# Optimization experiments

Measured on AMD Instinct MI355X. Metric: run time of the kernel, lower is better.

## Reference

```python
"""Hybrid decoder trunk: two layers of parallel head-group token mixing (Hymba style) plus a squared-ReLU MLP.

Each layer:
  h   = RMSNorm(x)
  P   = h @ w_in      single combined input projection; its columns are partitioned into
        [conv B | conv C | conv h | ret q | ret k | ret v | ret gate | mla c_q | mla c_kv | mla k_rope]
  A   = B * dwconv3(C * h_conv)                       short gated causal convolution, 256 channels
  Rt  = swish(g) * GroupRMS(chunkwise retention)      4 heads, per-head decay gamma_h
  M   = multi-head latent attention (low-rank q / kv, decoupled rotary key, QK-norm), 8 heads
  x   = x + concat(A, Rt, M) @ w_out                  single output projection
  x   = x + relu(RMSNorm(x) @ w_mlp_in)^2 @ w_mlp_out
16 learned meta tokens are prepended before layer 1 (positions 0..15) and dropped at the end.

Inputs:  x (BATCH, SEQ, D_MODEL) float32 and per-layer parameters stacked on a leading DEPTH axis.
Output:  (BATCH, SEQ, D_MODEL).
"""
import math
import jax, jax.numpy as jnp
from jax import lax

D_MODEL = 1024
BATCH = 32
SEQ = 2048
DEPTH = 2

N_META = 16
CHUNK = 128
Q_BLOCK = 128
CONV_W = 256
CONV_K = 3
RET_HEADS = 4
RET_DK = 64
RET_DV = 64
MLA_HEADS = 8
MLA_NOPE = 64
MLA_ROPE = 32
MLA_V = 64
MLA_QK = MLA_NOPE + MLA_ROPE
Q_LORA = 256
KV_LORA = 128
MIX_OUT = CONV_W + RET_HEADS * RET_DV + MLA_HEADS * MLA_V
D_FF = 4 * D_MODEL
ROPE_BASE = 10000.0
NORM_EPS = 1e-6
IN_SIZES = (CONV_W, CONV_W, CONV_W,
            RET_HEADS * RET_DK, RET_HEADS * RET_DK, RET_HEADS * RET_DV, RET_HEADS * RET_DV,
            Q_LORA, KV_LORA, MLA_ROPE)
D_IN = sum(IN_SIZES)


def rms_norm(x, g):
    xf = x.astype(jnp.float32)
    y = xf * lax.rsqrt(jnp.mean(jnp.square(xf), axis=-1, keepdims=True) + NORM_EPS)
    return (y * g.astype(jnp.float32)).astype(x.dtype)


def rope_tables(n_pos, dim, dtype):
    inv = 1.0 / (ROPE_BASE ** (jnp.arange(0, dim, 2, dtype=jnp.float32) / dim))
    ang = jnp.arange(n_pos, dtype=jnp.float32)[:, None] * inv[None, :]
    return jnp.cos(ang).astype(dtype), jnp.sin(ang).astype(dtype)


def apply_rope(x, cos, sin):
    x1, x2 = jnp.split(x, 2, axis=-1)
    c = cos[None, :, None, :]
    s = sin[None, :, None, :]
    return jnp.concatenate([x1 * c - x2 * s, x2 * c + x1 * s], axis=-1)


def causal_dwconv(u, w):
    return lax.conv_general_dilated(
        u, w[:, None, :].astype(u.dtype), window_strides=(1,), padding=[(CONV_K - 1, 0)],
        dimension_numbers=('NWC', 'WIO', 'NWC'), feature_group_count=u.shape[-1])


def chunkwise_retention(q, k, v):
    B, T, H, dk = q.shape
    dv = v.shape[-1]
    pad = CHUNK - N_META
    f32 = jnp.float32
    padw = ((0, 0), (pad, 0), (0, 0), (0, 0))
    qp = jnp.pad(q.astype(f32), padw)
    kp = jnp.pad(k.astype(f32), padw)
    vp = jnp.pad(v.astype(f32), padw)
    n = (T + pad) // CHUNK

    def to_chunks(a):
        return a.reshape(B, n, CHUNK, H, a.shape[-1]).transpose(1, 0, 3, 2, 4)

    log_g = jnp.log1p(-jnp.exp2(-5.0 - jnp.arange(H, dtype=f32)))
    idx = jnp.arange(CHUNK, dtype=f32)
    diff = idx[:, None] - idx[None, :]
    decay = jnp.where(diff >= 0, jnp.exp(jnp.maximum(diff, 0.0)[None] * log_g[:, None, None]), 0.0)
    xi = jnp.exp((idx[None, :] + 1.0) * log_g[:, None])[..., None]
    zeta = jnp.exp((CHUNK - 1.0 - idx[None, :]) * log_g[:, None])[..., None]
    chunk_decay = jnp.exp(CHUNK * log_g)[:, None, None]

    def step(state, xs):
        qc, kc, vc = xs
        scores = jnp.einsum('bhid,bhjd->bhij', qc, kc) * decay
        inner = jnp.einsum('bhij,bhje->bhie', scores, vc)
        cross = jnp.einsum('bhid,bhde->bhie', qc, state) * xi
        new_state = chunk_decay * state + jnp.einsum('bhjd,bhje->bhde', kc * zeta, vc)
        return new_state, inner + cross

    state0 = jnp.zeros((B, H, dk, dv), f32)
    _, out = lax.scan(step, state0, (to_chunks(qp), to_chunks(kp), to_chunks(vp)))
    out = out.transpose(1, 0, 3, 2, 4).reshape(B, n * CHUNK, H, dv)[:, pad:]
    return out.astype(q.dtype)


def block_causal_attention(q, k, v):
    T = q.shape[1]
    scale = 1.0 / math.sqrt(q.shape[-1])
    bounds = [(0, N_META)] + [(s, min(s + Q_BLOCK, T)) for s in range(N_META, T, Q_BLOCK)]
    outs = []
    for s, e in bounds:
        qb, kb, vb = q[:, s:e], k[:, :e], v[:, :e]
        logits = jnp.einsum('bqhd,bkhd->bhqk', qb, kb).astype(jnp.float32) * scale
        mask = jnp.arange(e)[None, :] <= jnp.arange(s, e)[:, None]
        p = jax.nn.softmax(jnp.where(mask, logits, -jnp.inf), axis=-1).astype(vb.dtype)
        outs.append(jnp.einsum('bhqk,bkhd->bqhd', p, vb))
    return jnp.concatenate(outs, axis=1)


def hybrid_layer(x, cos_r, sin_r, cos_m, sin_m, attn_norm_g, w_in, conv_w, ret_gn_g,
                 q_norm_g, w_uq, kv_norm_g, w_ukv, q_head_norm_g, k_head_norm_g, w_out,
                 mlp_norm_g, w_mlp_in, w_mlp_out):
    B, T, _ = x.shape
    h = rms_norm(x, attn_norm_g)
    proj = h @ w_in
    offs = []
    acc = 0
    for sz in IN_SIZES[:-1]:
        acc += sz
        offs.append(acc)
    cb, cc, ch, rq, rk, rv, rg, cq, ckv, kr = jnp.split(proj, offs, axis=-1)

    y_conv = cb * causal_dwconv(cc * ch, conv_w)

    q_r = apply_rope(rq.reshape(B, T, RET_HEADS, RET_DK), cos_r, sin_r)
    k_r = apply_rope(rk.reshape(B, T, RET_HEADS, RET_DK), cos_r, sin_r) * (RET_DK ** -0.5)
    v_r = rv.reshape(B, T, RET_HEADS, RET_DV)
    o_r = rms_norm(chunkwise_retention(q_r, k_r, v_r), ret_gn_g)
    y_ret = jax.nn.silu(rg) * o_r.reshape(B, T, RET_HEADS * RET_DV)

    q_m = (rms_norm(cq, q_norm_g) @ w_uq).reshape(B, T, MLA_HEADS, MLA_QK)
    kv = (rms_norm(ckv, kv_norm_g) @ w_ukv).reshape(B, T, MLA_HEADS, MLA_NOPE + MLA_V)
    k_nope, v_m = kv[..., :MLA_NOPE], kv[..., MLA_NOPE:]
    k_rope = jnp.broadcast_to(kr[:, :, None, :], (B, T, MLA_HEADS, MLA_ROPE))
    k_m = jnp.concatenate([k_nope, k_rope], axis=-1)
    q_m = rms_norm(q_m, q_head_norm_g)
    k_m = rms_norm(k_m, k_head_norm_g)
    q_m = jnp.concatenate([q_m[..., :MLA_NOPE], apply_rope(q_m[..., MLA_NOPE:], cos_m, sin_m)], axis=-1)
    k_m = jnp.concatenate([k_m[..., :MLA_NOPE], apply_rope(k_m[..., MLA_NOPE:], cos_m, sin_m)], axis=-1)
    y_mla = block_causal_attention(q_m, k_m, v_m).reshape(B, T, MLA_HEADS * MLA_V)

    x = x + jnp.concatenate([y_conv, y_ret, y_mla], axis=-1) @ w_out

    u = rms_norm(x, mlp_norm_g) @ w_mlp_in
    return x + jnp.square(jax.nn.relu(u)) @ w_mlp_out


def setup_inputs(seed: int = 0) -> dict:
    key = jax.random.key(seed)
    ks = jax.random.split(key, 16)
    nrm = jax.random.normal

    def gain(k, shape):
        return 1.0 + 0.02 * nrm(k, shape, jnp.float32)

    return {
        "x": nrm(ks[0], (BATCH, SEQ, D_MODEL), jnp.float32),
        "meta_tokens": nrm(ks[1], (N_META, D_MODEL), jnp.float32),
        "attn_norm_g": gain(ks[2], (DEPTH, D_MODEL)),
        "w_in": nrm(ks[3], (DEPTH, D_MODEL, D_IN), jnp.float32) * D_MODEL ** -0.5,
        "conv_w": nrm(ks[4], (DEPTH, CONV_K, CONV_W), jnp.float32) * CONV_K ** -0.5,
        "ret_gn_g": gain(ks[5], (DEPTH, RET_HEADS, RET_DV)),
        "q_norm_g": gain(ks[6], (DEPTH, Q_LORA)),
        "w_uq": nrm(ks[7], (DEPTH, Q_LORA, MLA_HEADS * MLA_QK), jnp.float32) * Q_LORA ** -0.5,
        "kv_norm_g": gain(ks[8], (DEPTH, KV_LORA)),
        "w_ukv": nrm(ks[9], (DEPTH, KV_LORA, MLA_HEADS * (MLA_NOPE + MLA_V)), jnp.float32) * KV_LORA ** -0.5,
        "q_head_norm_g": gain(ks[10], (DEPTH, MLA_QK)),
        "k_head_norm_g": gain(ks[11], (DEPTH, MLA_QK)),
        "w_out": nrm(ks[12], (DEPTH, MIX_OUT, D_MODEL), jnp.float32) * MIX_OUT ** -0.5,
        "mlp_norm_g": gain(ks[13], (DEPTH, D_MODEL)),
        "w_mlp_in": nrm(ks[14], (DEPTH, D_MODEL, D_FF), jnp.float32) * D_MODEL ** -0.5,
        "w_mlp_out": nrm(ks[15], (DEPTH, D_FF, D_MODEL), jnp.float32) * D_FF ** -0.5,
    }


def reference(x, meta_tokens, attn_norm_g, w_in, conv_w, ret_gn_g, q_norm_g, w_uq, kv_norm_g,
              w_ukv, q_head_norm_g, k_head_norm_g, w_out, mlp_norm_g, w_mlp_in, w_mlp_out):
    B = x.shape[0]
    meta = jnp.broadcast_to(meta_tokens.astype(x.dtype)[None], (B, N_META, D_MODEL))
    h = jnp.concatenate([meta, x], axis=1)
    T = h.shape[1]
    cos_r, sin_r = rope_tables(T, RET_DK, h.dtype)
    cos_m, sin_m = rope_tables(T, MLA_ROPE, h.dtype)
    for l in range(DEPTH):
        h = hybrid_layer(h, cos_r, sin_r, cos_m, sin_m, attn_norm_g[l], w_in[l], conv_w[l],
                         ret_gn_g[l], q_norm_g[l], w_uq[l], kv_norm_g[l], w_ukv[l],
                         q_head_norm_g[l], k_head_norm_g[l], w_out[l], mlp_norm_g[l],
                         w_mlp_in[l], w_mlp_out[l])
    return h[:, N_META:]
```

## Files before the change

### kernel.hip

```cpp
#include <hip/hip_runtime.h>
#include <hip/hip_cooperative_groups.h>
#include <cstdio>
#include <cstdint>
#include <cmath>
namespace cg = cooperative_groups;
#ifndef MK_MULTI
#define MK_MULTI 0
#endif
namespace pg8 {
#define PG8_LAS __attribute__((address_space(3)))
typedef unsigned short bf16_t;
typedef short bf16x8 __attribute__((ext_vector_type(8)));
typedef float f32x4 __attribute__((ext_vector_type(4)));
typedef unsigned u32x4 __attribute__((ext_vector_type(4)));
typedef unsigned u32x2 __attribute__((ext_vector_type(2)));
constexpr int BM = 256, BK = 64, HALF = 128, HTB = HALF * BK * 2  , STAGE_BYTES = 8 * HTB, NXCD = 8, WGM = 8;

__host__ __device__ __forceinline__ int lds_byte(int r, int c) { const int st = (r >> 4) * 2 + (c >> 5), rr = r & 15, cc = c & 31, ob = rr * 64 + cc * 2; return st * 1024 + (ob ^ (((ob >> 9) & 1) << 5)); }
__host__ __device__ __forceinline__ void stage_rc(int b, int& R, int& C) { const int st = b / 1024, sb = b % 1024, swz = sb ^ (((sb >> 9) & 1) << 5); R = (st >> 1) * 16 + swz / 64; C = (st & 1) * 32 + (swz % 64) / 2; }
__host__ __device__ __forceinline__ int perm32(int rho) { const int n = rho >> 4, i = rho & 15; return 8 * (i >> 2) + 4 * n + (i & 3); }

__device__ __forceinline__ int opaque_tid() { int t = threadIdx.x; asm volatile("" : "+v"(t)); return t; }
struct Unit { int pm, pn; };
struct Gemm { const bf16_t* A; const bf16_t* Bt; int M, N, K, lda; };
// ... 146 lines not shown
            const char* a3 = a2 + kstep; const char* b3 = b2 + kstep;
            if (last && has_next) S.a_ready(nxt);
            if constexpr (SP2) {
            PG8_LDB(B0, 0, 0); PG8_LDB(B1, 0, 1); PG8_SCHED; PG8_LDA(At, 0, 0); PG8_STAGE(PG8_SA(1, 1), a1 + hstepA, voffA);
            PG8_WAIT_V(8); PG8_WAIT_L(0); PG8_BAR; PG8_MMA(0, 0, At, B0); PG8_MMA(0, 1, At, B1); PG8_BAR; PG8_SCHED;
            PG8_LDA(At, 0, 1); PG8_STAGE(PG8_SB(0, 0), b2, voffB); PG8_STAGE(PG8_SB(0, 1), b2 + hstepB, voffB); PG8_STAGE(PG8_SA(0, 0), a2, voffA);
            PG8_WAIT_V(8); PG8_WAIT_L(0); PG8_BAR; PG8_MMA(1, 0, At, B0); PG8_MMA(1, 1, At, B1); PG8_BAR; PG8_SCHED;
            PG8_LDB(B0, 1, 0); PG8_LDB(B1, 1, 1); PG8_SCHED; PG8_LDA(At, 1, 0); PG8_STAGE(PG8_SA(0, 1), a2 + hstepA, voffA);
            PG8_WAIT_V(8); PG8_WAIT_L(0); PG8_BAR; PG8_MMA(0, 0, At, B0); PG8_MMA(0, 1, At, B1); PG8_BAR; PG8_SCHED;
            PG8_LDA(At, 1, 1); PG8_STAGE(PG8_SB(1, 0), b3, voffB); PG8_STAGE(PG8_SB(1, 1), b3 + hstepB, voffB); PG8_STAGE(PG8_SA(1, 0), a3, voffA);
            PG8_WAIT_V(8); PG8_WAIT_L(0); PG8_BAR; PG8_MMA(1, 0, At, B0); PG8_MMA(1, 1, At, B1); PG8_BAR; PG8_SCHED;
            } else {
            PG8_LDB(B0, 0, 0); PG8_SCHED; PG8_LDA(At, 0, 0); PG8_STAGE(PG8_SA(1, 1), a1 + hstepA, voffA);
            PG8_WAIT_L(8); PG8_BAR; PG8_WAIT_L(0); PG8_MMA(0, 0, At, B0); PG8_BAR; PG8_SCHED;
            PG8_LDB(B1, 0, 1); PG8_STAGE(PG8_SB(0, 0), b2, voffB);
            PG8_BAR; PG8_WAIT_L(0); PG8_MMA(0, 1, At, B1); PG8_BAR;
            PG8_LDA(At, 0, 1); PG8_STAGE(PG8_SA(0, 0), a2, voffA);
            PG8_BAR; PG8_WAIT_L(0); PG8_MMA(1, 0, At, B0); PG8_BAR; PG8_SCHED;
            PG8_STAGE(PG8_SB(0, 1), b2 + hstepB, voffB);
            PG8_WAIT_V(6); PG8_BAR; PG8_MMA(1, 1, At, B1); PG8_BAR;
            PG8_LDB(B0, 1, 0); PG8_SCHED; PG8_LDA(At, 1, 0); PG8_STAGE(PG8_SA(0, 1), a2 + hstepA, voffA);
            PG8_WAIT_L(8); PG8_BAR; PG8_WAIT_L(0); PG8_MMA(0, 0, At, B0); PG8_BAR; PG8_SCHED;
            PG8_LDB(B1, 1, 1); PG8_STAGE(PG8_SB(1, 0), b3, voffB);
            PG8_BAR; PG8_WAIT_L(0); PG8_MMA(0, 1, At, B1); PG8_BAR;
            PG8_LDA(At, 1, 1); PG8_STAGE(PG8_SA(1, 0), a3, voffA);
            PG8_BAR; PG8_WAIT_L(0); PG8_MMA(1, 0, At, B0); PG8_BAR; PG8_SCHED;
            PG8_STAGE(PG8_SB(1, 1), b3 + hstepB, voffB);
            PG8_WAIT_V(6); PG8_BAR; PG8_MMA(1, 1, At, B1); PG8_BAR;
            }
        }
        if constexpr (ALIGN_EPI) { if (wr == 0) PG8_BAR; }
        if constexpr (!Epi::AFTER_DRAIN) { E(acc, cur, wr, wc, fr, fq); S.done(cur); }
        if (!has_next) break;
#pragma unroll
        for (int a = 0; a < 2; ++a)
#pragma unroll
            for (int b = 0; b < 2; ++b)
#pragma unroll
                for (int m = 0; m < 4; ++m)
#pragma unroll
                    for (int n = 0; n < 2; ++n) acc[a][b][m][n] = (f32x4){0.f, 0.f, 0.f, 0.f};
        cur = nxt; cA = nA; cB = nB; ++ui;
        if constexpr (ALIGN_EPI) { if (wr == 1) PG8_BAR; }
    }
    PG8_WAIT_V(0);
    if constexpr (!ALIGN_EPI) { if (wr == 0) PG8_BAR; }
    PG8_BAR;
    if constexpr (Epi::AFTER_DRAIN) { E.fused(acc, cur, wr, wc, fr, fq, lds, wid, lane); S.done(cur); }
#undef PG8_SA
#undef PG8_SB
#undef PG8_STAGE
#undef PG8_LDA
#undef PG8_LDB
#undef PG8_MMA
#undef PG8_WAIT_V
#undef PG8_WAIT_L
#undef PG8_BAR
#undef PG8_SCHED
}
}

#define GAS __attribute__((address_space(1)))
#define LAS __attribute__((address_space(3)))
typedef unsigned short bf16;
typedef unsigned u32x4 __attribute__((ext_vector_type(4)));
typedef unsigned u32x2 __attribute__((ext_vector_type(2)));
typedef float f32x4 __attribute__((ext_vector_type(4)));
typedef float f32x2 __attribute__((ext_vector_type(2)));
typedef short bf16x8 __attribute__((ext_vector_type(8)));
typedef float f32x16 __attribute__((ext_vector_type(16)));
constexpr int DM = 1024, BATCH = 32, SEQ = 2048, NMETA = 16, TT = SEQ + NMETA, DIN = 2208, DINP = 2304, DFF = 4096, DEPTH = 2;
constexpr int MREAL = BATCH * SEQ, MR0 = MREAL, MV = MREAL + NMETA, M = MREAL + 256;
static_assert(MREAL % 256 == 0, "row tiles");
__device__ __forceinline__ int rowof(int b, int t) { return t < NMETA ? MR0 + t : b * SEQ + (t - NMETA); }
constexpr int C_CB = 0, C_CC = 256, C_CH = 512, C_RQ = 768, C_RK = 1024, C_RV = 1280, C_RG = 1536, C_CQ = 1792, C_CKV = 2048, C_KR = 2176;
constexpr float EPS = 1e-6f;
constexpr float QSCALE = 0.10206207261596575f * 1.4426950408889634f;
constexpr size_t MiB = 1u << 20;
constexpr size_t WS_RT = 1 * MiB, WS_MT = 1 * MiB + 768 * 1024;
constexpr size_t WS_WIN = 4 * MiB, WS_WUQ = 13 * MiB, WS_WUKV = 14 * MiB, WS_WOUT = 15 * MiB, WS_W1 = 19 * MiB, WS_W2 = 35 * MiB;
constexpr size_t WS_X = 52 * MiB, WS_XN = 310 * MiB, WS_PROJ = 440 * MiB, WS_QRAW = 731 * MiB, WS_KV = 828 * MiB, WS_H = 440 * MiB, WS_SSX = 958 * MiB, WS_SSQ = 964 * MiB, WS_SSKV = 966 * MiB, WS_SQA = 968 * MiB, WS_END = 969 * MiB;
static_assert(WS_X + (size_t)M * DM * 4 <= WS_XN && WS_XN + (size_t)M * DM * 2 <= WS_PROJ && WS_PROJ + (size_t)M * DINP * 2 <= WS_QRAW && WS_QRAW + (size_t)M * 768 * 2 <= WS_KV &&
              WS_KV + (size_t)M * 1024 * 2 <= WS_SSX && WS_H + (size_t)M * DFF * 2 <= WS_SSX && WS_SSX + (size_t)M * 64 <= WS_SSQ && WS_SSQ + (size_t)M * 16 <= WS_SSKV && WS_SSKV + (size_t)M * 16 <= WS_SQA && WS_SQA + (size_t)M * 4 <= WS_END, "d_ws map");
constexpr int NWAVES = 8, LDS_BYTES = 147456;

__device__ __forceinline__ unsigned f2bf(float f) { unsigned u = __builtin_bit_cast(unsigned, f); return (u + 0x7fffu + ((u >> 16) & 1u)) >> 16; }
__device__ __forceinline__ unsigned pk2(float lo, float hi) { return f2bf(lo) | (f2bf(hi) << 16); }
__device__ __forceinline__ float bflo(unsigned w) { return __uint_as_float(w << 16); }
__device__ __forceinline__ float bfhi(unsigned w) { return __uint_as_float(w & 0xffff0000u); }
__device__ __forceinline__ float bf1(bf16 h) { return __uint_as_float((unsigned)h << 16); }
__device__ __forceinline__ float wave_sum(float v) {
#pragma unroll
    for (int o = 1; o < 64; o <<= 1) v += __shfl_xor(v, o);
    return v;
}
__device__ __forceinline__ float half_sum(float v) {
#pragma unroll
    for (int o = 1; o < 32; o <<= 1) v += __shfl_xor(v, o);
    return v;
}

namespace att {
typedef float f32x2_t __attribute__((ext_vector_type(2))); typedef __bf16 bf16x2_t __attribute__((ext_vector_type(2)));
__device__ __forceinline__ unsigned cvtpk(float lo, float hi) { f32x2_t v = {lo, hi}; bf16x2_t b = __builtin_convertvector(v, bf16x2_t); return __builtin_bit_cast(unsigned, b); }
constexpr int VP = 144;
__device__ __forceinline__ float xhalf_max(float v) { auto rr = __builtin_amdgcn_permlane32_swap(__float_as_uint(v), __float_as_uint(v), false, false); return fmaxf(__uint_as_float(rr[0]), __uint_as_float(rr[1])); }
__device__ __forceinline__ float xhalf_sum(float v) { auto rr = __builtin_amdgcn_permlane32_swap(__float_as_uint(v), __float_as_uint(v), false, false); return __uint_as_float(rr[0]) + __uint_as_float(rr[1]); }
template <int DQK, bool SM>
__device__ __forceinline__ void unit(LAS unsigned char* lds, const bf16* Q, int ldq, const bf16* K, int ldk, const bf16* V, int ldv, bf16* O, int ldo,
                                     const bf16* G, int ldg, const float* gain, float lg2, int b, int q0, int qend, const int tid_in, const float* sqa, const float* qgain, const f32x2* mtab) {
    constexpr int KP = DQK * 2 + 16, CH = DQK / 8, ND = DQK / 16, KB = 64 * KP, VB = 64 * VP, SB = KB + VB;
    int tid_o = tid_in; asm volatile("" : "+v"(tid_o));
    const int tid = tid_o, lane = tid & 63, wid = __builtin_amdgcn_readfirstlane(tid >> 6), r32 = lane & 31, hi = lane >> 5;
    const int q0w = q0 + 32 * wid, tq = q0w + r32;
    const bool wact = q0w < qend;
    bf16x8 qr[ND];
    const int qrow = rowof(b, tq < TT ? tq : TT - 1);
    { const bf16* qp = Q + (size_t)qrow * ldq + 8 * hi;
#pragma unroll
      for (int d0 = 0; d0 < ND; ++d0) qr[d0] = *(const bf16x8*)(qp + 16 * d0); }
    if (SM) {
        const int tpos = tq < TT ? tq : TT - 1;
        float ss = 0.f;
#pragma unroll
        for (int d0 = 0; d0 < ND; ++d0) { const u32x4 w = __builtin_bit_cast(u32x4, qr[d0]);
#pragma unroll
            for (int e = 0; e < 4; ++e) { const float a0 = bflo(w[e]), a1 = bfhi(w[e]); ss += a0 * a0 + a1 * a1; } }
        ss = xhalf_sum(ss);
        const float rs = QSCALE / sqrtf(ss * (1.f / 96.f) + EPS);
#pragma unroll
        for (int d0 = 0; d0 < 4; ++d0) { const u32x4 w = __builtin_bit_cast(u32x4, qr[d0]); const f32x4 g0 = *(const f32x4*)(qgain + 16 * d0 + 8 * hi), g1 = *(const f32x4*)(qgain + 16 * d0 + 8 * hi + 4); u32x4 o;
            o[0] = cvtpk(bflo(w[0]) * rs * g0[0], bfhi(w[0]) * rs * g0[1]); o[1] = cvtpk(bflo(w[1]) * rs * g0[2], bfhi(w[1]) * rs * g0[3]);
            o[2] = cvtpk(bflo(w[2]) * rs * g1[0], bfhi(w[2]) * rs * g1[1]); o[3] = cvtpk(bflo(w[3]) * rs * g1[2], bfhi(w[3]) * rs * g1[3]);
            qr[d0] = __builtin_bit_cast(bf16x8, o); }
        { const u32x4 w1 = __builtin_bit_cast(u32x4, qr[4]), w2 = __builtin_bit_cast(u32x4, qr[5]); const f32x4* cs = (const f32x4*)(mtab + tpos * 16 + 8 * hi);
          const float* ga = qgain + 64 + 8 * hi; const float* gb = qgain + 80 + 8 * hi; u32x4 o1, o2;
#pragma unroll
          for (int e = 0; e < 4; ++e) { const f32x4 c4 = cs[e];
              const float a0 = bflo(w1[e]) * rs * ga[2 * e], a1 = bfhi(w1[e]) * rs * ga[2 * e + 1], b0 = bflo(w2[e]) * rs * gb[2 * e], b1 = bfhi(w2[e]) * rs * gb[2 * e + 1];
              o1[e] = cvtpk(a0 * c4.x - b0 * c4.y, a1 * c4.z - b1 * c4.w); o2[e] = cvtpk(b0 * c4.x + a0 * c4.y, b1 * c4.z + a1 * c4.w); }
          qr[4] = __builtin_bit_cast(bf16x8, o1); qr[5] = __builtin_bit_cast(bf16x8, o2); }
    }
    const int ntiles = (qend - 1) / 64 + 1;
    const int nw = wact ? ((q0w + 31) / 64 + 1 < ntiles ? (q0w + 31) / 64 + 1 : ntiles) : 0;
    const int nfull = (q0w + 1) / 64;
    const int kkey0 = tid / CH, kch0 = tid % CH, kkey1 = (tid + 512) / CH, kch1 = (tid + 512) % CH;
    const bool has2 = (64 * CH > 512) && (tid + 512 < 64 * CH);
    const int vkey = tid & 63, vch = tid >> 6;
    const int pr32 = (r32 & 0x13) | ((r32 & 4) << 1) | ((r32 & 8) >> 1);
    const int koff = pr32 * KP + 16 * hi, voff = KB + r32 * VP + 16 * hi;
    u32x4 kreg0, kreg1 = {0u, 0u, 0u, 0u}, vreg;
#define ATT_LOAD(j) do { int r0_ = 64 * (j) + kkey0; r0_ = r0_ < TT ? r0_ : TT - 1; kreg0 = *(const u32x4*)(K + (size_t)rowof(b, r0_) * ldk + 8 * kch0); \
        if (has2) { int r1_ = 64 * (j) + kkey1; r1_ = r1_ < TT ? r1_ : TT - 1; kreg1 = *(const u32x4*)(K + (size_t)rowof(b, r1_) * ldk + 8 * kch1); } \
        int rv_ = 64 * (j) + vkey; rv_ = rv_ < TT ? rv_ : TT - 1; vreg = *(const u32x4*)(V + (size_t)rowof(b, rv_) * ldv + 8 * vch); } while (0)
#define ATT_STORE(so) do { *(LAS u32x4*)(lds + (so) + kkey0 * KP + 16 * kch0) = kreg0; if (has2) *(LAS u32x4*)(lds + (so) + kkey1 * KP + 16 * kch1) = kreg1; \
        LAS unsigned char* vd_ = lds + (so) + KB + (8 * vch) * VP + 2 * vkey; \
        _Pragma("unroll") for (int i_ = 0; i_ < 8; ++i_) { const unsigned w_ = vreg[i_ >> 1]; *(LAS unsigned short*)(vd_ + i_ * VP) = (unsigned short)((i_ & 1) ? (w_ >> 16) : (w_ & 0xffffu)); } } while (0)
#define ATT_KREAD(so) do { const LAS unsigned char* kb_ = lds + (so) + koff; \
        _Pragma("unroll") for (int d0 = 0; d0 < ND; ++d0) { kf0[d0] = *(const LAS bf16x8*)(kb_ + 32 * d0); kf1[d0] = *(const LAS bf16x8*)(kb_ + 32 * KP + 32 * d0); } } while (0)
#define ATT_VREAD(so) do { const LAS unsigned char* vb_ = lds + (so) + voff; \
        _Pragma("unroll") for (int ks = 0; ks < 4; ++ks) { vf0[ks] = *(const LAS bf16x8*)(vb_ + 32 * ks); vf1[ks] = *(const LAS bf16x8*)(vb_ + 32 * VP + 32 * ks); } } while (0)
#define ATT_QKM(S0, S1) do { \
        _Pragma("unroll") for (int r_ = 0; r_ < 16; ++r_) { S0[r_] = 0.f; S1[r_] = 0.f; } \
        _Pragma("unroll") for (int d0 = 0; d0 < ND; ++d0) { \
            S0 = __builtin_amdgcn_mfma_f32_32x32x16_bf16(kf0[d0], qr[d0], S0, 0, 0, 0); S1 = __builtin_amdgcn_mfma_f32_32x32x16_bf16(kf1[d0], qr[d0], S1, 0, 0, 0); } } while (0)
#define ATT_QKI(S0, S1, so) do { const LAS unsigned char* kb_ = lds + (so) + koff; \
        _Pragma("unroll") for (int r_ = 0; r_ < 16; ++r_) { S0[r_] = 0.f; S1[r_] = 0.f; } \
// ... 75 lines not shown
        if (SM) {
            const float l = xhalf_sum(l_run), inv = 1.f / l;
            if (tq < qend) { bf16* op = O + (size_t)qrow * ldo + 4 * hi;
#pragma unroll
                for (int g = 0; g < 4; ++g) {
                    u32x2 a, bq; a.x = cvtpk(o0[4 * g] * inv, o0[4 * g + 1] * inv); a.y = cvtpk(o0[4 * g + 2] * inv, o0[4 * g + 3] * inv);
                    bq.x = cvtpk(o1[4 * g] * inv, o1[4 * g + 1] * inv); bq.y = cvtpk(o1[4 * g + 2] * inv, o1[4 * g + 3] * inv);
                    *(u32x2*)(op + 8 * g) = a; *(u32x2*)(op + 32 + 8 * g) = bq; } }
        } else {
            float ss = 0.f;
#pragma unroll
            for (int r = 0; r < 16; ++r) ss += o0[r] * o0[r] + o1[r] * o1[r];
            ss = xhalf_sum(ss);
            const float rs = 1.0f / sqrtf(ss * (1.f / 64.f) + EPS);
            if (tq < qend) { bf16* op = O + (size_t)qrow * ldo + 4 * hi; const bf16* gp = G + (size_t)qrow * ldg + 4 * hi; const float* gn = gain + 4 * hi;
#pragma unroll
                for (int g = 0; g < 4; ++g) {
#pragma unroll
                    for (int db = 0; db < 2; ++db) {
                        const u32x2 gw = *(const u32x2*)(gp + 32 * db + 8 * g); const f32x4 ga = *(const f32x4*)(gn + 32 * db + 8 * g);
                        float gv[4] = {bflo(gw.x), bfhi(gw.x), bflo(gw.y), bfhi(gw.y)}; float y[4];
#pragma unroll
                        for (int e = 0; e < 4; ++e) { const float ov = db ? o1[4 * g + e] : o0[4 * g + e]; const float sg = gv[e] / (1.f + __expf(-gv[e])); y[e] = ov * rs * ga[e] * sg; }
                        u32x2 w; w.x = cvtpk(y[0], y[1]); w.y = cvtpk(y[2], y[3]); *(u32x2*)(op + 32 * db + 8 * g) = w; } } }
        }
    }
}
}

struct Args { const float* in[16]; float* out; unsigned char* ws; int ph_lo, ph_hi; };
typedef const __attribute__((address_space(4))) Args* KArgsP;
#define RT   ((f32x2*)(ws + WS_RT))
#define MT   ((f32x2*)(ws + WS_MT))
#define WIN  ((bf16*)(ws + WS_WIN))
#define WUQ  ((bf16*)(ws + WS_WUQ))
#define WUKV ((bf16*)(ws + WS_WUKV))
#define WOUT ((bf16*)(ws + WS_WOUT))
#define W1   ((bf16*)(ws + WS_W1))
#define W2   ((bf16*)(ws + WS_W2))
#define XR   ((bf16*)(ws + WS_X))
#define XN   ((bf16*)(ws + WS_XN))
#define MIX  ((bf16*)(ws + WS_XN))
#define PROJ ((bf16*)(ws + WS_PROJ))
#define QRAW ((bf16*)(ws + WS_QRAW))
#define KVR  ((bf16*)(ws + WS_KV))
#define HB   ((bf16*)(ws + WS_H))
#define SSX  ((float*)(ws + WS_SSX))
#define SSQ  ((float*)(ws + WS_SSQ))
#define SSKV ((float*)(ws + WS_SSKV))
#define SQA  ((float*)(ws + WS_SQA))
enum { I_X = 0, I_META, I_ANG, I_WIN, I_CONVW, I_RETG, I_QNG, I_WUQ, I_KVNG, I_WUKV, I_QHG, I_KHG, I_WOUT, I_MLPG, I_W1, I_W2 };
constexpr int NPP = 7, NPHASE = 1 + NPP * DEPTH;

__device__ __forceinline__ void p0_transpose_item(const float* W, const float* gk, int K, int N, bf16* WT, LAS float* scr, int item, int lane) {
    const int nblk = N / 32, kb = item / nblk, nb = item % nblk, k0 = 64 * kb, n0 = 32 * nb;
#pragma unroll 8
    for (int i = 0; i < 32; ++i) { const int kk = 2 * i + (lane >> 5); const float gv = gk ? gk[k0 + kk] : 1.f; scr[kk * 33 + (lane & 31)] = W[(size_t)(k0 + kk) * N + n0 + (lane & 31)] * gv; }
    asm volatile("s_waitcnt lgkmcnt(0)" ::: "memory");
    const int c = lane & 7;
#pragma unroll
    for (int j = 0; j < 4; ++j) { const int n = (lane >> 3) + 8 * j; const LAS float* s = scr + (8 * c) * 33 + n;
        u32x4 o; o.x = pk2(s[0 * 33], s[1 * 33]); o.y = pk2(s[2 * 33], s[3 * 33]); o.z = pk2(s[4 * 33], s[5 * 33]); o.w = pk2(s[6 * 33], s[7 * 33]);
        *(u32x4*)(WT + (size_t)(n0 + n) * K + k0 + 8 * c) = o; }
    asm volatile("s_waitcnt lgkmcnt(0)" ::: "memory");
}
__device__ __forceinline__ void row_prep(const float* xrow, bf16* orow, float* ss16, int lane) {
    const f32x4* xr = (const f32x4*)xrow + lane;
    f32x4 v[4]; float s = 0.f;
#pragma unroll
    for (int j = 0; j < 4; ++j) { v[j] = xr[64 * j]; s += (v[j].x * v[j].x + v[j].y * v[j].y) + (v[j].z * v[j].z + v[j].w * v[j].w); }
    const float tot = wave_sum(s);
    if (lane < 16) ss16[lane] = lane == 0 ? tot : 0.f;
    unsigned long long* o8 = (unsigned long long*)orow + lane;
#pragma unroll
    for (int j = 0; j < 4; ++j) o8[64 * j] = (unsigned long long)att::cvtpk(v[j].x, v[j].y) | ((unsigned long long)att::cvtpk(v[j].z, v[j].w) << 32);
}
__device__ __forceinline__ f32x2 cossin(float ang) {
    const float n = rintf(ang * 0.15915494309189535f);
    float r = fmaf(-n, 6.28125f, ang); r = fmaf(-n, 0.0019353071795864769f, r);
    const float rev = r * 0.15915494309189535f;
    f32x2 o; o.x = __builtin_amdgcn_cosf(rev); o.y = __builtin_amdgcn_sinf(rev); return o;
}

struct EpiMeta { int mode, need_rs; float rs_div; bf16* O; int ldc; bf16* xr; };
__device__ __forceinline__ void meta_gemm(const bf16* A, int lda, const bf16* Bt, int N, int K, const EpiMeta& E, int gw, int NGW, int lane) {
    for (int n = gw; n < N; n += NGW) {
        float acc[16], ssa[16];
#pragma unroll
        for (int r = 0; r < 16; ++r) { acc[r] = 0.f; ssa[r] = 0.f; }
        for (int c = lane; c < K / 8; c += 64) {
            const u32x4 w = *(const u32x4*)(Bt + (size_t)n * K + 8 * c);
            float wf[8];
#pragma unroll
            for (int e = 0; e < 4; ++e) { wf[2 * e] = bflo(w[e]); wf[2 * e + 1] = bfhi(w[e]); }
#pragma unroll
            for (int r = 0; r < 16; ++r) { const u32x4 a = *(const u32x4*)(A + (size_t)r * lda + 8 * c);
#pragma unroll
                for (int e = 0; e < 4; ++e) { const float a0 = bflo(a[e]), a1 = bfhi(a[e]); acc[r] += a0 * wf[2 * e] + a1 * wf[2 * e + 1]; ssa[r] += a0 * a0 + a1 * a1; } }
        }
        float mine = 0.f, myss = 0.f;
#pragma unroll
        for (int r = 0; r < 16; ++r) { const float s = wave_sum(acc[r]), q = E.need_rs ? wave_sum(ssa[r]) : 0.f; if (lane == r) { mine = s; myss = q; } }
        if (lane < 16) { const int r = lane;
            if (E.mode < 2) { float v = mine * (E.need_rs ? 1.0f / sqrtf(myss * E.rs_div + EPS) : 1.f); if (E.mode == 1) { v = fmaxf(v, 0.f); v = v * v; } E.O[(size_t)(MR0 + r) * E.ldc + n] = (bf16)f2bf(v); }
            else { bf16* p = E.xr + (size_t)(MR0 + r) * DM + n; *p = (bf16)f2bf(bf1(*p) + mine); } }
    }
}

__global__ void __launch_bounds__(NWAVES * 64, 2) hybrid_fwd(Args args) {
    extern __shared__ __attribute__((aligned(16))) unsigned char lds_raw[];
    LAS unsigned char* lds = (LAS unsigned char*)lds_raw;
    cg::grid_group grid = cg::this_grid();
    const int G = gridDim.x, NGW = G * NWAVES;
    const int wave_s = __builtin_amdgcn_readfirstlane((int)threadIdx.x >> 6);
    const int lo = args.ph_lo, hi = args.ph_hi;
    for (int ph = lo; ph < hi; ++ph) {
        KArgsP ap = (KArgsP)__builtin_amdgcn_kernarg_segment_ptr(); asm volatile("" : "+s"(ap));
        unsigned char* const ws = ap->ws;
        int wave = wave_s; asm volatile("" : "+s"(wave));
        int lane = (int)__builtin_amdgcn_mbcnt_hi(~0u, __builtin_amdgcn_mbcnt_lo(~0u, 0u)); asm volatile("" : "+v"(lane));
        const int tid = wave * 64 + lane, gw = blockIdx.x * NWAVES + wave;
        const int l = ph == 0 ? 0 : (ph - 1) / NPP, k = ph == 0 ? -1 : (ph - 1) % NPP;
        if (k == -1) {
            LAS float* scr = (LAS float*)(lds + wave * 16384);
            constexpr int I_IN = 16 * 69, I_UQ = 4 * 24, I_UKV = 2 * 32, I_O = 16 * 32, I_1 = 16 * 128, I_2 = 64 * 32, I_L = I_IN + I_UQ + I_UKV + I_O + I_1 + I_2;
            for (int it = gw; it < DEPTH * I_L; it += NGW) {
                const int ll = it / I_L; int r = it - ll * I_L;
                if (r < I_IN) { p0_transpose_item(ap->in[I_WIN] + (size_t)ll * DM * DIN, ap->in[I_ANG] + ll * DM, DM, DIN, WIN + (size_t)ll * DINP * DM, scr, r, lane); continue; } r -= I_IN;
                if (r < I_UQ) { p0_transpose_item(ap->in[I_WUQ] + (size_t)ll * 256 * 768, ap->in[I_QNG] + ll * 256, 256, 768, WUQ + (size_t)ll * 768 * 256, scr, r, lane); continue; } r -= I_UQ;
                if (r < I_UKV) { p0_transpose_item(ap->in[I_WUKV] + (size_t)ll * 128 * 1024, ap->in[I_KVNG] + ll * 128, 128, 1024, WUKV + (size_t)ll * 1024 * 128, scr, r, lane); continue; } r -= I_UKV;
                if (r < I_O) { p0_transpose_item(ap->in[I_WOUT] + (size_t)ll * DM * DM, nullptr, DM, DM, WOUT + (size_t)ll * DM * DM, scr, r, lane); continue; } r -= I_O;
                if (r < I_1) { p0_transpose_item(ap->in[I_W1] + (size_t)ll * DM * DFF, ap->in[I_MLPG] + ll * DM, DM, DFF, W1 + (size_t)ll * DFF * DM, scr, r, lane); continue; } r -= I_1;
                p0_transpose_item(ap->in[I_W2] + (size_t)ll * DFF * DM, nullptr, DFF, DM, W2 + (size_t)ll * DM * DFF, scr, r, lane);
            }
            for (int it = gw; it < DEPTH * (DINP - DIN); it += NGW) {
                const int ll = it / (DINP - DIN), r = DIN + it % (DINP - DIN); u32x4* p = (u32x4*)(WIN + ((size_t)ll * DINP + r) * DM) + lane;
                u32x4 z = {0u, 0u, 0u, 0u}; asm volatile("" : "+v"(z));
                p[0] = z; p[64] = z;
            }
            for (int e = blockIdx.x * 512 + tid; e < TT * 32; e += G * 512) { const int t = e >> 5, i = e & 31; const float inv = exp2f(-13.287712379549449f * (float)(2 * i) * (1.f / 64.f)); RT[e] = cossin((float)t * inv); }
            for (int e = blockIdx.x * 512 + tid; e < TT * 16; e += G * 512) { const int t = e >> 4, i = e & 15; const float inv = exp2f(-13.287712379549449f * (float)(2 * i) * (1.f / 32.f)); MT[e] = cossin((float)t * inv); }
            for (int m = gw; m < MV; m += NGW) {
                const float* src = m >= MR0 ? ap->in[I_META] + (size_t)(m - MR0) * DM : ap->in[I_X] + (size_t)m * DM;
                row_prep(src, XR + (size_t)m * DM, SSX + (size_t)m * 16, lane); }
        } else if (k == 0 || k == 1 || k == 4 || k == 5 || k == 6) {
            const int ng = k == 1 ? 2 : 1;
            for (int gi = 0; gi < ng; ++gi) {
                pg8::Gemm g; pg8::EpiAny E; E.xr = XR; E.out = ap->out; E.O = nullptr; E.ldc = 0; E.ssx = SSX; E.rs_src = nullptr; E.rs_cnt = 16; E.rs_div = 1.f / 1024.f; E.ssq = nullptr; E.sskv = nullptr;
                EpiMeta Em; Em.need_rs = 0; Em.rs_div = 1.f / 1024.f; Em.O = nullptr; Em.ldc = 0; Em.xr = XR;
                if (k == 0)      { g = pg8::Gemm{XR, WIN + (size_t)l * DINP * DM, MREAL, DINP, DM, DM}; E.mode = 0; E.perm = 1; E.O = PROJ; E.ldc = DINP; E.rs_src = SSX; E.ssq = SSQ; E.sskv = SSKV; Em.need_rs = 1; }
                else if (k == 1 && gi == 0) { g = pg8::Gemm{PROJ + C_CQ, WUQ + (size_t)l * 768 * 256, MREAL, 768, 256, DINP}; E.mode = 0; E.perm = 1; E.O = QRAW; E.ldc = 768; E.rs_src = SSQ; E.rs_cnt = 4; E.rs_div = 1.f / 256.f; Em.need_rs = 1; Em.rs_div = 1.f / 256.f; }
                else if (k == 1) { g = pg8::Gemm{PROJ + C_CKV, WUKV + (size_t)l * 1024 * 128, MREAL, 1024, 128, DINP}; E.mode = 0; E.perm = 1; E.O = KVR; E.ldc = 1024; E.rs_src = SSKV; E.rs_cnt = 4; E.rs_div = 1.f / 128.f; Em.need_rs = 1; Em.rs_div = 1.f / 128.f; }
                else if (k == 4) { g = pg8::Gemm{MIX, WOUT + (size_t)l * DM * DM, MREAL, DM, DM, DM}; E.mode = 2; E.perm = 0; }
                else if (k == 5) { g = pg8::Gemm{XR, W1 + (size_t)l * DFF * DM, MREAL, DFF, DM, DM}; E.mode = 1; E.perm = 1; E.O = HB; E.ldc = DFF; E.rs_src = SSX; Em.need_rs = 1; }
                else             { g = pg8::Gemm{HB, W2 + (size_t)l * DM * DFF, MREAL, DM, DFF, DFF}; E.mode = (l == DEPTH - 1) ? 3 : 2; E.perm = 0; }
                Em.mode = E.mode; Em.O = E.O; Em.ldc = E.ldc;
                pg8::StaticOrder S; S.init(MREAL, g.N, G, (int)blockIdx.x);
                pg8::gemm_phase<pg8::EpiAny, pg8::StaticOrder, true, true>(lds, g, S, E, tid);
                if (E.mode != 3) meta_gemm(g.A + (size_t)MR0 * g.lda, g.lda, g.Bt, g.N, g.K, Em, gw, NGW, lane);
            }
            if (k == 1) {
                const float* cw = ap->in[I_CONVW] + l * 3 * 256;
                for (int it = blockIdx.x * 512 + tid; it < MV * 32; it += G * 512) {
                    const int m = it >> 5, c = (it & 31) * 8; const int t = m >= MR0 ? m - MR0 : (m & (SEQ - 1)) + NMETA; const bf16* pr = PROJ + (size_t)m * DINP;
                    const u32x4 cbv = *(const u32x4*)(pr + C_CB + c); float a[8];
#pragma unroll
                    for (int e = 0; e < 8; ++e) a[e] = 0.f;
#pragma unroll
                    for (int j = 0; j < 3; ++j) { const int tj = t - 2 + j; if (tj >= 0) { const int mj = (m >= MR0 || tj >= NMETA) ? m - (2 - j) : MR0 + tj;
                            const bf16* p2 = PROJ + (size_t)mj * DINP; const u32x4 ccv = *(const u32x4*)(p2 + C_CC + c), chv = *(const u32x4*)(p2 + C_CH + c);
                            const f32x4 w0 = *(const f32x4*)(cw + j * 256 + c), w1 = *(const f32x4*)(cw + j * 256 + c + 4);
#pragma unroll
                            for (int e = 0; e < 4; ++e) { const float wl = e < 2 ? w0[2 * e] : w1[2 * e - 4], wh = e < 2 ? w0[2 * e + 1] : w1[2 * e - 3];
                                a[2 * e] += wl * (bflo(ccv[e]) * bflo(chv[e])); a[2 * e + 1] += wh * (bfhi(ccv[e]) * bfhi(chv[e])); } } }
                    u32x4 o;
#pragma unroll
                    for (int e = 0; e < 4; ++e) o[e] = att::cvtpk(bflo(cbv[e]) * a[2 * e], bfhi(cbv[e]) * a[2 * e + 1]);
                    *(u32x4*)(MIX + (size_t)m * DM + c) = o;
                }
                for (int it = blockIdx.x * 512 + tid; it < MV * 32; it += G * 512) {
                    const int m = it >> 5, j = it & 31, w = j >> 4, h = (j >> 2) & 3, i0 = (j & 3) * 8; const int t = m >= MR0 ? m - MR0 : (m & (SEQ - 1)) + NMETA;
                    bf16* p = PROJ + (size_t)m * DINP + (w ? C_RK : C_RQ) + 64 * h + i0; const float sc = w ? 0.125f : 1.f;
                    const u32x4 x1 = *(const u32x4*)p, x2 = *(const u32x4*)(p + 32); const f32x4* cs = (const f32x4*)(RT + t * 32 + i0);
                    u32x4 o1, o2;
#pragma unroll
                    for (int e = 0; e < 4; ++e) { const f32x4 c4 = cs[e]; const float a0 = bflo(x1[e]), a1 = bfhi(x1[e]), b0 = bflo(x2[e]), b1 = bfhi(x2[e]);
                        o1[e] = att::cvtpk((a0 * c4.x - b0 * c4.y) * sc, (a1 * c4.z - b1 * c4.w) * sc); o2[e] = att::cvtpk((b0 * c4.x + a0 * c4.y) * sc, (b1 * c4.z + a1 * c4.w) * sc); }
                    *(u32x4*)p = o1; *(u32x4*)(p + 32) = o2;
                }
            }
        } else if (k == 2) {
            const float* kg = ap->in[I_KHG] + l * 96;
            for (int it = blockIdx.x * 512 + tid; it < MV * 8; it += G * 512) {
                const int m = it >> 3, h = it & 7; const int t = m >= MR0 ? m - MR0 : (m & (SEQ - 1)) + NMETA;
                const f32x4* mt = (const f32x4*)(MT + t * 16);
                { bf16* kn = KVR + (size_t)m * 1024 + 128 * h; bf16* pr = PROJ + (size_t)m * DINP; bf16* ko = pr + 96 * h; u32x4 w[8], r[4]; float ssn = 0.f, ssr = 0.f;
#pragma unroll
                  for (int c = 0; c < 8; ++c) w[c] = *(const u32x4*)(kn + 8 * c);
#pragma unroll
                  for (int c = 0; c < 4; ++c) r[c] = *(const u32x4*)(pr + C_KR + 8 * c);
#pragma unroll
                  for (int c = 0; c < 8; ++c)
#pragma unroll
                      for (int e = 0; e < 4; ++e) { const float a0 = bflo(w[c][e]), a1 = bfhi(w[c][e]); ssn += a0 * a0 + a1 * a1; }
#pragma unroll
                  for (int c = 0; c < 4; ++c)
#pragma unroll
                      for (int e = 0; e < 4; ++e) { const float a0 = bflo(r[c][e]), a1 = bfhi(r[c][e]); ssr += a0 * a0 + a1 * a1; }
                  const float rs = 1.0f / sqrtf((ssn + ssr) * (1.f / 96.f) + EPS), rn = rs;
#pragma unroll
                  for (int c = 0; c < 8; ++c) { u32x4 o;
#pragma unroll
                      for (int e = 0; e < 4; ++e) o[e] = att::cvtpk(bflo(w[c][e]) * rn * kg[8 * c + 2 * e], bfhi(w[c][e]) * rn * kg[8 * c + 2 * e + 1]);
                      *(u32x4*)(ko + 8 * c) = o; }
#pragma unroll
                  for (int cc = 0; cc < 2; ++cc) { u32x4 o1, o2;
#pragma unroll
                      for (int e = 0; e < 4; ++e) { const int i = 8 * cc + 2 * e; const f32x4 c4 = mt[4 * cc + e];
                          const float a0 = bflo(r[cc][e]) * rs * kg[64 + i], a1 = bfhi(r[cc][e]) * rs * kg[64 + i + 1], b0 = bflo(r[2 + cc][e]) * rs * kg[80 + i], b1 = bfhi(r[2 + cc][e]) * rs * kg[80 + i + 1];
                          o1[e] = att::cvtpk(a0 * c4.x - b0 * c4.y, a1 * c4.z - b1 * c4.w); o2[e] = att::cvtpk(b0 * c4.x + a0 * c4.y, b1 * c4.z + a1 * c4.w); }
                      *(u32x4*)(ko + 64 + 8 * cc) = o1; *(u32x4*)(ko + 80 + 8 * cc) = o2; }
                }
            }
        } else {
            for (int item = blockIdx.x; item < 524; item += G) {
                if (item < 256 || (item >= 512 && item < 520)) { const bool meta = item >= 512; const int b = meta ? 0 : item >> 3, h = item & 7;
                    const bf16* Qp = QRAW + 96 * h; const bf16* Kp = PROJ + 96 * h; const bf16* Vp = KVR + 128 * h + 64; bf16* Op = MIX + 512 + 64 * h;
                    if (meta) att::unit<96, true>(lds, Qp, 768, Kp, DINP, Vp, 1024, Op, DM, nullptr, 0, nullptr, 0.f, b, 0, 16, tid, SQA, ap->in[I_QHG] + l * 96, MT);
                    else for (int blk = 8; blk >= 1; --blk) { const int q0 = 16 + 256 * (blk - 1);
                        att::unit<96, true>(lds, Qp, 768, Kp, DINP, Vp, 1024, Op, DM, nullptr, 0, nullptr, 0.f, b, q0, q0 + 256, tid, SQA, ap->in[I_QHG] + l * 96, MT); }
                } else { const bool meta = item >= 520; const int it = item - 256, bh = it >> 1, hf = it & 1, b = meta ? 0 : bh >> 2, h = meta ? item - 520 : bh & 3;
                    const bf16* Pp = PROJ + 64 * h; bf16* Op = MIX + 256 + 64 * h; const float* gn = ap->in[I_RETG] + l * 256 + 64 * h;
                    const float lg2 = log2f(1.0f - exp2f(-5.0f - (float)h)); const unsigned bm = hf ? 0x0CCu : 0x132u;
                    if (meta) att::unit<64, false>(lds, Pp + C_RQ, DINP, Pp + C_RK, DINP, Pp + C_RV, DINP, Op, DM, Pp + C_RG, DINP, gn, lg2, b, 0, 16, tid, nullptr, nullptr, nullptr);
                    else for (int blk = 8; blk >= 1; --blk) { if (!((bm >> blk) & 1u)) continue; const int q0 = 16 + 256 * (blk - 1);
                        att::unit<64, false>(lds, Pp + C_RQ, DINP, Pp + C_RK, DINP, Pp + C_RV, DINP, Op, DM, Pp + C_RG, DINP, gn, lg2, b, q0, q0 + 256, tid, nullptr, nullptr, nullptr); }
                }
            }
        }
        if (ph + 1 < hi) grid.sync();
    }
}

extern "C" void kernel_launch(void* const* d_in, const int* in_sizes, int n_in, void* d_out, int out_size, void* d_ws, size_t ws_size, hipStream_t stream) {
    static int grid = 0;
    if (grid == 0) {
        if (n_in != 16 || out_size != MREAL * DM || ws_size < WS_END) { fprintf(stderr, "kernel_launch: unexpected shapes (n_in %d, out %d, ws %zu)\n", n_in, out_size, ws_size); grid = -1; return; }
        int dev = 0, cus = 0, per_cu = 0;
        if (hipGetDevice(&dev) != hipSuccess || hipDeviceGetAttribute(&cus, hipDeviceAttributeMultiprocessorCount, dev) != hipSuccess) { grid = -1; return; }
        if (hipFuncSetAttribute((const void*)hybrid_fwd, hipFuncAttributeMaxDynamicSharedMemorySize, LDS_BYTES) != hipSuccess) { fprintf(stderr, "kernel_launch: hipFuncSetAttribute failed\n"); grid = -1; return; }
        if (hipOccupancyMaxActiveBlocksPerMultiprocessor(&per_cu, (const void*)hybrid_fwd, NWAVES * 64, LDS_BYTES) != hipSuccess || per_cu < 1) { fprintf(stderr, "kernel_launch: occupancy query says %d\n", per_cu); per_cu = 1; }
        (void)hipGetLastError();
        grid = cus;
    }
    if (grid < 0) return;
    Args a{};
    for (int i = 0; i < 16; ++i) a.in[i] = (const float*)d_in[i];
    a.out = (float*)d_out; a.ws = (unsigned char*)d_ws;
#if MK_MULTI
    for (int ph = 0; ph < NPHASE; ++ph) { a.ph_lo = ph; a.ph_hi = ph + 1; hipLaunchKernelGGL(hybrid_fwd, dim3(grid), dim3(NWAVES * 64), LDS_BYTES, stream, a); }
#else
    a.ph_lo = 0; a.ph_hi = NPHASE;
    void* kargs[] = {&a};
    const hipError_t e = hipLaunchCooperativeKernel((const void*)hybrid_fwd, dim3(grid), dim3(NWAVES * 64), kargs, LDS_BYTES, stream);
    if (e != hipSuccess) fprintf(stderr, "kernel_launch: cooperative launch failed: %s (grid %d)\n", hipGetErrorString(e), grid);
#endif
}
```

Before: 5.120 ms.

## Replace cooperative grid.sync with hierarchical per-XCD atomic barrier

Swaps the cooperative-groups grid barrier between phases, except the first, for a custom two-level barrier. Blocks first synchronize within their XCD using per-XCD counters, then one leader per XCD meets at a global counter. The point is to cut barrier latency and cross-die atomic traffic across the many phase boundaries. In exchange it adds a memset of the barrier words at every launch, a spin-timeout escape path, and the risk of memory-ordering or counting bugs. The barrier words sit at offset 0 of the workspace, and the first 16 KiB must not overlap other workspace data.

```diff
diff --git a/kernel.hip b/kernel.hip
--- a/kernel.hip
+++ b/kernel.hip
@@ -252,7 +252,7 @@
 constexpr size_t WS_X = 52 * MiB, WS_XN = 310 * MiB, WS_PROJ = 440 * MiB, WS_QRAW = 731 * MiB, WS_KV = 828 * MiB, WS_H = 440 * MiB, WS_SSX = 958 * MiB, WS_SSQ = 964 * MiB, WS_SSKV = 966 * MiB, WS_SQA = 968 * MiB, WS_END = 969 * MiB;
 static_assert(WS_X + (size_t)M * DM * 4 <= WS_XN && WS_XN + (size_t)M * DM * 2 <= WS_PROJ && WS_PROJ + (size_t)M * DINP * 2 <= WS_QRAW && WS_QRAW + (size_t)M * 768 * 2 <= WS_KV &&
               WS_KV + (size_t)M * 1024 * 2 <= WS_SSX && WS_H + (size_t)M * DFF * 2 <= WS_SSX && WS_SSX + (size_t)M * 64 <= WS_SSQ && WS_SSQ + (size_t)M * 16 <= WS_SSKV && WS_SSKV + (size_t)M * 16 <= WS_SQA && WS_SQA + (size_t)M * 4 <= WS_END, "d_ws map");
-constexpr int NWAVES = 8, LDS_BYTES = 147456;
+constexpr int NWAVES = 8, LDS_BYTES = 147456, XB_LDS_OFF = 131072 + 256;
 
 __device__ __forceinline__ unsigned f2bf(float f) { unsigned u = __builtin_bit_cast(unsigned, f); return (u + 0x7fffu + ((u >> 16) & 1u)) >> 16; }
 __device__ __forceinline__ unsigned pk2(float lo, float hi) { return f2bf(lo) | (f2bf(hi) << 16); }
@@ -494,6 +494,74 @@
     f32x2 o; o.x = __builtin_amdgcn_cosf(rev); o.y = __builtin_amdgcn_sinf(rev); return o;
 }
 
+#define XB_TMO      128
+#define XB_XCNT(j)  (256  + 64 * (j))
+#define XB_XSUB(j)  (1280 + 64 * (j))
+#define XB_XGEN(j)  (2304 + 64 * (j))
+#define XB_TOP      3328
+#define XB_TOPGEN   3392
+#define XCD_BAR_WORDS 3456
+#define XB_SPIN_CAP (1u << 18)
+
+__device__ __forceinline__ unsigned xb_ld(unsigned* p)              { return __hip_atomic_load(p, __ATOMIC_RELAXED, __HIP_MEMORY_SCOPE_AGENT); }
+__device__ __forceinline__ unsigned xb_add(unsigned* p, unsigned v) { return __hip_atomic_fetch_add(p, v, __ATOMIC_RELAXED, __HIP_MEMORY_SCOPE_AGENT); }
+__device__ __forceinline__ unsigned xb_xcc_id() { return (unsigned)__builtin_amdgcn_s_getreg((3 << 11) | 20) & 0xFu; }
+#define XB_SPIN(cond, bar) do { unsigned _sp = 0; while (cond) { __builtin_amdgcn_s_sleep(1); \
+    if ((++_sp & 255u) == 0u) { if (xb_ld(&(bar)[XB_TMO])) break; if (_sp > XB_SPIN_CAP) { atomicAdd(&(bar)[XB_TMO], 1u); break; } } } } while (0)
+
+struct XcdBarrier {
+    unsigned* bar; unsigned x;
+    volatile LAS unsigned* st;
+};
+
+__device__ __forceinline__ XcdBarrier xcd_barrier_post(unsigned* bar, volatile LAS unsigned* st) {
+    XcdBarrier b; b.bar = bar; b.x = xb_xcc_id(); b.st = st;
+    if (threadIdx.x == 0) (void)xb_add(&bar[XB_XCNT(b.x)], 1u);
+    return b;
+}
+__device__ __forceinline__ void xcd_barrier_complete(unsigned* bar, unsigned x, unsigned& nloc, unsigned& nx) {
+    const unsigned G = gridDim.x * gridDim.y * gridDim.z;
+    unsigned sum, cnt, mine, sp = 0u;
+    for (;;) {
+        sum = 0u; cnt = 0u; mine = 0u;
+#pragma unroll
+        for (unsigned j = 0; j < 16; ++j) { const unsigned c = xb_ld(&bar[XB_XCNT(j)]); sum += c; cnt += (c > 0u) ? 1u : 0u; mine = (j == x) ? c : mine; }
+        if (sum == G) break;
+        __builtin_amdgcn_s_sleep(1);
+        if ((++sp & 255u) == 0u) { if (xb_ld(&bar[XB_TMO])) break; if (sp > XB_SPIN_CAP) { atomicAdd(&bar[XB_TMO], 1u); break; } }
+    }
+    nloc = mine > 0u ? mine : 1u; nx = cnt > 0u ? cnt : 1u;
+}
+
+__device__ __forceinline__ void xcd_barrier(const XcdBarrier& b) {
+    asm volatile("s_waitcnt vmcnt(0)" ::: "memory");
+    __syncthreads();
+    if (threadIdx.x == 0) {
+        unsigned* bar = b.bar;
+        __builtin_amdgcn_s_waitcnt(0);
+        unsigned nloc = b.st[0], nx = b.st[1];
+        if (nloc == 0u) { xcd_barrier_complete(bar, b.x, nloc, nx); b.st[0] = nloc; b.st[1] = nx; }
+        const unsigned old = xb_add(&bar[XB_XSUB(b.x)], 1u);
+        const unsigned gen = old / nloc;
+        if (old + 1u == (gen + 1u) * nloc) {
+            __builtin_amdgcn_fence(__ATOMIC_RELEASE, "agent");
+            asm volatile("s_waitcnt vmcnt(0)" ::: "memory");
+            const unsigned og = xb_add(&bar[XB_TOP], 1u);
+            const unsigned tg = og / nx;
+            if (og + 1u == (tg + 1u) * nx) xb_add(&bar[XB_TOPGEN], 1u);
+            else XB_SPIN(xb_ld(&bar[XB_TOPGEN]) == tg, bar);
+            __builtin_amdgcn_fence(__ATOMIC_ACQUIRE, "agent");
+            xb_add(&bar[XB_XGEN(b.x)], 1u);
+            asm volatile("s_waitcnt vmcnt(0)" ::: "memory");
+        } else {
+            XB_SPIN(xb_ld(&bar[XB_XGEN(b.x)]) == gen, bar);
+            __builtin_amdgcn_fence(__ATOMIC_ACQUIRE, "agent");
+            asm volatile("s_waitcnt vmcnt(0)" ::: "memory");
+        }
+    }
+    __syncthreads();
+}
+
 struct EpiMeta { int mode, need_rs; float rs_div; bf16* O; int ldc; bf16* xr; };
 __device__ __forceinline__ void meta_gemm(const bf16* A, int lda, const bf16* Bt, int N, int K, const EpiMeta& E, int gw, int NGW, int lane) {
     for (int n = gw; n < N; n += NGW) {
@@ -525,6 +593,9 @@
     cg::grid_group grid = cg::this_grid();
     const int G = gridDim.x, NGW = G * NWAVES;
     const int wave_s = __builtin_amdgcn_readfirstlane((int)threadIdx.x >> 6);
+    if (threadIdx.x < 2) ((LAS unsigned*)(lds + XB_LDS_OFF))[threadIdx.x] = 0u;
+    __syncthreads();
+    if (args.ph_hi - args.ph_lo > 1) (void)xcd_barrier_post((unsigned*)args.ws, (volatile LAS unsigned*)(lds + XB_LDS_OFF));
     const int lo = args.ph_lo, hi = args.ph_hi;
     for (int ph = lo; ph < hi; ++ph) {
         KArgsP ap = (KArgsP)__builtin_amdgcn_kernarg_segment_ptr(); asm volatile("" : "+s"(ap));
@@ -650,7 +721,10 @@
                 }
             }
         }
-        if (ph + 1 < hi) grid.sync();
+        if (ph + 1 < hi) {
+            if (ph == lo) grid.sync();
+            else { XcdBarrier xbar; xbar.bar = (unsigned*)ws; xbar.x = xb_xcc_id(); xbar.st = (volatile LAS unsigned*)(lds + XB_LDS_OFF); xcd_barrier(xbar); }
+        }
     }
 }
 
@@ -666,6 +740,7 @@
         grid = cus;
     }
     if (grid < 0) return;
+    if (hipMemsetAsync(d_ws, 0, 16384, stream) != hipSuccess) { fprintf(stderr, "kernel_launch: hipMemsetAsync of the barrier words failed\n"); return; }
     Args a{};
     for (int i = 0; i < 16; ++i) a.in[i] = (const float*)d_in[i];
     a.out = (float*)d_out; a.ws = (unsigned char*)d_ws;
```

Result: faster. 4.941 ms (-3.5%).
